# Kernel tuning notes

Measured on AMD Instinct MI355X. Metric: run time of the kernel, lower is better.

The kernel has to match this reference:

```python
"""Hybrid parallel-branch decoder block with adaLN conditioning.

Inputs:
  x : (BATCH, SEQ, D_MODEL) float32 residual stream
  c : (BATCH, D_MODEL) float32 per-sequence conditioning vector
  plus all learned parameters (leading DEPTH axis on per-layer tensors).
Output: (BATCH, SEQ, D_MODEL)

Per layer:
  mod = silu(c) W_ada + b_ada -> shift1, scale1, gate1, shift2, scale2, gate2
  h   = RMSNorm(x) * (1 + scale1) + shift1
  one combined input projection h W_in, columns partitioned into
    GLA  q, k, v, output gate, low-rank forget-gate down-projection
    FoX  q, k, v, per-head forget-gate logits
    two per-channel branch gates (one per branch)
  branch A: gated linear attention (chunked, data-dependent diagonal decay)
  branch B: forgetting attention (softmax + cumulative log-forget bias), 128-query blocks
  merged = sig(gA) * (o_A W_A) + sig(gB) * (o_B W_B);  x += gate1 * merged W_out
  x += gate2 * relu(h2 W_1)^2 W_2  with h2 = RMSNorm(x) * (1 + scale2) + shift2
Final RMSNorm.
"""
import math
import jax, jax.numpy as jnp
from jax import lax
import numpy as np

D_MODEL = 2048
BATCH = 8
SEQ = 2048
DEPTH = 1

GLA_HEADS = 4
GLA_DK = D_MODEL // 2
GLA_DV = D_MODEL
GLA_HK = GLA_DK // GLA_HEADS
GLA_HV = GLA_DV // GLA_HEADS
GLA_RANK = 16
GLA_TAU = 16.0
GLA_CHUNK = 64
FOX_HEADS = 16
FOX_HD = D_MODEL // FOX_HEADS
FOX_BLOCK = 128
FOX_W = FOX_HEADS * FOX_HD
D_FF = 4 * D_MODEL
N_MOD = 6
EPS = 1e-6

IN_SIZES = (GLA_DK, GLA_DK, GLA_DV, GLA_DV, GLA_RANK,
            FOX_W, FOX_W, FOX_W, FOX_HEADS,
            D_MODEL, D_MODEL)
D_IN = 2 * GLA_DK + 2 * GLA_DV + GLA_RANK + 3 * FOX_W + FOX_HEADS + 2 * D_MODEL


def _split_points():
    return [int(v) for v in np.cumsum(np.array(IN_SIZES))[:-1]]


def rms_norm(x, g):
    xf = x.astype(jnp.float32)
    y = xf * lax.rsqrt(jnp.mean(xf * xf, axis=-1, keepdims=True) + EPS)
    return (y * g.astype(jnp.float32)).astype(x.dtype)


def to_heads(t, n):
    b, s, _ = t.shape
    return t.reshape(b, s, n, -1).transpose(0, 2, 1, 3)


def merge_heads(t):
    b, h, s, d = t.shape
    return t.transpose(0, 2, 1, 3).reshape(b, s, h * d)


def gla_chunked(q, k, v, log_a):
    """S_t = diag(a_t) S_{t-1} + k_t^T v_t ; o_t = q_t S_t.
    q, k, log_a: (B, H, S, dk); v: (B, H, S, dv). Chunked over GLA_CHUNK positions."""
    B, H, S, dk = q.shape
    dv = v.shape[-1]
    n_chunks = S // GLA_CHUNK

    def chunks(t):
        return t.astype(jnp.float32).reshape(B, H, n_chunks, GLA_CHUNK, t.shape[-1]).transpose(2, 0, 1, 3, 4)

    causal = jnp.tril(jnp.ones((GLA_CHUNK, GLA_CHUNK), dtype=bool))

    def step(state, inp):
        qc, kc, vc, lac = inp
        b = jnp.cumsum(lac, axis=-2)
        b_last = b[..., -1:, :]
        q_dec = qc * jnp.exp(b)
        attn = jnp.einsum('bhtd,bhsd->bhts', q_dec, kc * jnp.exp(-b))
        attn = jnp.where(causal, attn, 0.0)
        o = jnp.einsum('bhts,bhsv->bhtv', attn, vc) + jnp.einsum('bhtd,bhdv->bhtv', q_dec, state)
        k_dec = kc * jnp.exp(b_last - b)
        state = state * jnp.swapaxes(jnp.exp(b_last), -1, -2) + jnp.einsum('bhsd,bhsv->bhdv', k_dec, vc)
        return state, o

    state0 = jnp.zeros((B, H, dk, dv), jnp.float32)
    _, o = lax.scan(step, state0, (chunks(q), chunks(k), chunks(v), chunks(log_a)))
    return o.transpose(1, 2, 0, 3, 4).reshape(B, H, S, dv).astype(v.dtype)


def forgetting_attention(q, k, v, log_f):
    """logit[t,s] = q_t.k_s / sqrt(d) + sum_{s<j<=t} log f_j, causal softmax.
    q, k, v: (B, H, S, d); log_f: (B, H, S) float32. Swept in FOX_BLOCK-query blocks,
    each block reading only its causal key prefix."""
    S = q.shape[2]
    scale = 1.0 / math.sqrt(q.shape[-1])
    cum = jnp.cumsum(log_f, axis=-1)
    outs = []
    for i in range(S // FOX_BLOCK):
        q0, end = i * FOX_BLOCK, (i + 1) * FOX_BLOCK
        qb = q[:, :, q0:end]
        kb, vb = k[:, :, :end], v[:, :, :end]
        s = jnp.einsum('bhtd,bhsd->bhts', qb, kb).astype(jnp.float32) * scale
        s = s + cum[:, :, q0:end, None] - cum[:, :, None, :end]
        qpos = jnp.arange(q0, end)[:, None]
        kpos = jnp.arange(end)[None, :]
        s = jnp.where(kpos <= qpos, s, -jnp.inf)
        p = jax.nn.softmax(s, axis=-1).astype(v.dtype)
        outs.append(jnp.einsum('bhts,bhsd->bhtd', p, vb))
    return jnp.concatenate(outs, axis=2)


def setup_inputs(seed: int = 0) -> dict:
    key = jax.random.key(seed)
    ks = jax.random.split(key, 20)
    f32 = jnp.float32
    nrm = lambda k, shape, s: jax.random.normal(k, shape, f32) * s
    D = D_MODEL
    return {
        "x": nrm(ks[0], (BATCH, SEQ, D), 1.0),
        "c": nrm(ks[1], (BATCH, D), 1.0),
        "w_ada": nrm(ks[2], (DEPTH, D, N_MOD * D), 0.5 * D ** -0.5),
        "b_ada": nrm(ks[3], (DEPTH, N_MOD * D), 0.01),
        "g_norm1": 1.0 + nrm(ks[4], (DEPTH, D), 0.05),
        "w_in": nrm(ks[5], (DEPTH, D, D_IN), D ** -0.5),
        "w_gla_a_up": nrm(ks[6], (DEPTH, GLA_RANK, GLA_DK), GLA_RANK ** -0.5),
        "b_gla_a": 1.0 + nrm(ks[7], (DEPTH, GLA_DK), 0.5),
        "g_gla_out": 1.0 + nrm(ks[8], (DEPTH, GLA_HV), 0.05),
        "b_fox_f": 2.0 + nrm(ks[9], (DEPTH, FOX_HEADS), 1.0),
        "w_proj_gla": nrm(ks[10], (DEPTH, GLA_DV, D), GLA_DV ** -0.5),
        "w_proj_fox": nrm(ks[11], (DEPTH, FOX_W, D), FOX_W ** -0.5),
        "w_out": nrm(ks[12], (DEPTH, D, D), D ** -0.5),
        "g_norm2": 1.0 + nrm(ks[13], (DEPTH, D), 0.05),
        "w_ff1": nrm(ks[14], (DEPTH, D, D_FF), D ** -0.5),
        "w_ff2": nrm(ks[15], (DEPTH, D_FF, D), D_FF ** -0.5),
        "g_final": 1.0 + nrm(ks[16], (D,), 0.05),
    }


def reference(x, c, w_ada, b_ada, g_norm1, w_in, w_gla_a_up, b_gla_a, g_gla_out, b_fox_f,
              w_proj_gla, w_proj_fox, w_out, g_norm2, w_ff1, w_ff2, g_final):
    cond = jax.nn.silu(c)
    split_pts = _split_points()
    for l in range(DEPTH):
        mod = (cond @ w_ada[l] + b_ada[l])[:, None, :]
        shift1, scale1, gate1, shift2, scale2, gate2 = jnp.split(mod, N_MOD, axis=-1)

        h = rms_norm(x, g_norm1[l]) * (1.0 + scale1) + shift1
        proj = h @ w_in[l]
        (gq, gk, gv, gg, ga_low, fq, fk, fv, f_logit, gate_a, gate_b) = jnp.split(proj, split_pts, axis=-1)

        log_a = jax.nn.log_sigmoid((ga_low @ w_gla_a_up[l] + b_gla_a[l]).astype(jnp.float32)) / GLA_TAU
        o_a = gla_chunked(to_heads(gq * (GLA_HK ** -0.5), GLA_HEADS), to_heads(gk, GLA_HEADS),
                          to_heads(gv, GLA_HEADS), to_heads(log_a, GLA_HEADS))
        o_a = merge_heads(rms_norm(o_a, g_gla_out[l])) * jax.nn.silu(gg)

        log_f = jax.nn.log_sigmoid((f_logit + b_fox_f[l]).astype(jnp.float32)).transpose(0, 2, 1)
        o_b = merge_heads(forgetting_attention(to_heads(fq, FOX_HEADS), to_heads(fk, FOX_HEADS),
                                               to_heads(fv, FOX_HEADS), log_f))

        merged = jax.nn.sigmoid(gate_a) * (o_a @ w_proj_gla[l]) + jax.nn.sigmoid(gate_b) * (o_b @ w_proj_fox[l])
        x = x + gate1 * (merged @ w_out[l])

        h2 = rms_norm(x, g_norm2[l]) * (1.0 + scale2) + shift2
        x = x + gate2 * (jnp.square(jax.nn.relu(h2 @ w_ff1[l])) @ w_ff2[l])
    return rms_norm(x, g_final)
```

## Files before the change

### kernel.hip

```cpp
#include <hip/hip_runtime.h>
#include <hip/hip_cooperative_groups.h>
#include <cstdio>
#include <cstdint>
namespace cg = cooperative_groups;
namespace pg8 {
#define PG8_LAS __attribute__((address_space(3)))
typedef unsigned short bf16_t;
typedef short bf16x8 __attribute__((ext_vector_type(8)));
typedef float f32x4 __attribute__((ext_vector_type(4)));
typedef unsigned u32x4 __attribute__((ext_vector_type(4)));
constexpr int BM = 256, BK = 64, HALF = 128, HTB = HALF * BK * 2  , STAGE_BYTES = 8 * HTB, NXCD = 8, WGM = 4;

__host__ __device__ __forceinline__ int lds_byte(int r, int c) { const int st = (r >> 4) * 2 + (c >> 5), rr = r & 15, cc = c & 31, ob = rr * 64 + cc * 2; return st * 1024 + (ob ^ (((ob >> 9) & 1) << 5)); }
__host__ __device__ __forceinline__ void stage_rc(int b, int& R, int& C) { const int st = b / 1024, sb = b % 1024, swz = sb ^ (((sb >> 9) & 1) << 5); R = (st >> 1) * 16 + swz / 64; C = (st & 1) * 32 + (swz % 64) / 2; }
__host__ __device__ __forceinline__ int perm32(int rho) { const int n = rho >> 4, i = rho & 15; return 8 * (i >> 2) + 4 * n + (i & 3); }

struct Unit { int pm, pn, z; };
struct Gemm { const bf16_t* A; const bf16_t* Bt; int M, N, K; const bf16_t* A2; const bf16_t* Bt2; };

struct StaticOrder {
    int nM, nN, nwg, G, c, wgm;
    __host__ __device__ void init(int M, int N, int G_, int c_, int wgm_ = WGM) { nM = M / BM; nN = N / BM; nwg = nM * nN; G = G_; c = c_; wgm = wgm_; }
    __host__ __device__ bool next(int i, Unit& u) const {
        const long L = (long)i * G + c; if (L >= nwg) return false;
// ... 68 lines not shown
    }
    for (;;) {
        const bool has_next = S.next(ui + 1, nxt);
        const char* nA = has_next ? (const char*)(nxt.z ? g.A2 : g.A) + (size_t)nxt.pm * tstep : cA; const char* nB = has_next ? (const char*)(nxt.z ? g.Bt2 : g.Bt) + (size_t)nxt.pn * tstep : cB;
        for (int t = 0; t < nt; t += 2) {
            const bool last = (t == nt - 2);
            const char* a1 = cA + (size_t)(t + 1) * kstep;
            const char* a2 = last ? nA : cA + (size_t)(t + 2) * kstep; const char* b2 = last ? nB : cB + (size_t)(t + 2) * kstep;
            const char* a3 = a2 + kstep; const char* b3 = b2 + kstep;
            if (last && has_next) S.a_ready(nxt);
            if constexpr (SP2) {
            PG8_LDB(B0, 0, 0); PG8_LDB(B1, 0, 1); PG8_SCHED; PG8_LDA(At, 0, 0); PG8_STAGE(PG8_SA(1, 1), a1 + hstep, voffA);
            PG8_WAIT_V(8); PG8_WAIT_L(0); PG8_BAR; PG8_MMA(0, 0, At, B0); PG8_MMA(0, 1, At, B1); PG8_BAR; PG8_SCHED;
            PG8_LDA(At, 0, 1); PG8_STAGE(PG8_SB(0, 0), b2, voffB); PG8_STAGE(PG8_SB(0, 1), b2 + hstep, voffB); PG8_STAGE(PG8_SA(0, 0), a2, voffA);
            PG8_WAIT_V(8); PG8_WAIT_L(0); PG8_BAR; PG8_MMA(1, 0, At, B0); PG8_MMA(1, 1, At, B1); PG8_BAR; PG8_SCHED;
            PG8_LDB(B0, 1, 0); PG8_LDB(B1, 1, 1); PG8_SCHED; PG8_LDA(At, 1, 0); PG8_STAGE(PG8_SA(0, 1), a2 + hstep, voffA);
            PG8_WAIT_V(8); PG8_WAIT_L(0); PG8_BAR; PG8_MMA(0, 0, At, B0); PG8_MMA(0, 1, At, B1); PG8_BAR; PG8_SCHED;
            PG8_LDA(At, 1, 1); PG8_STAGE(PG8_SB(1, 0), b3, voffB); PG8_STAGE(PG8_SB(1, 1), b3 + hstep, voffB); PG8_STAGE(PG8_SA(1, 0), a3, voffA);
            PG8_WAIT_V(8); PG8_WAIT_L(0); PG8_BAR; PG8_MMA(1, 0, At, B0); PG8_MMA(1, 1, At, B1); PG8_BAR; PG8_SCHED;
            } else {
            PG8_LDB(B0, 0, 0); PG8_SCHED; PG8_LDA(At, 0, 0); PG8_STAGE(PG8_SA(1, 1), a1 + hstep, voffA);
            PG8_WAIT_L(8); PG8_BAR; PG8_WAIT_L(0); PG8_MMA(0, 0, At, B0); PG8_BAR; PG8_SCHED;
            PG8_LDB(B1, 0, 1); PG8_STAGE(PG8_SB(0, 0), b2, voffB);
            PG8_BAR; PG8_WAIT_L(0); PG8_MMA(0, 1, At, B1); PG8_BAR;
            PG8_LDA(At, 0, 1); PG8_STAGE(PG8_SA(0, 0), a2, voffA);
            PG8_BAR; PG8_WAIT_L(0); PG8_MMA(1, 0, At, B0); PG8_BAR; PG8_SCHED;
            PG8_STAGE(PG8_SB(0, 1), b2 + hstep, voffB);
            PG8_WAIT_V(6); PG8_BAR; PG8_MMA(1, 1, At, B1); PG8_BAR;
            PG8_LDB(B0, 1, 0); PG8_SCHED; PG8_LDA(At, 1, 0); PG8_STAGE(PG8_SA(0, 1), a2 + hstep, voffA);
            PG8_WAIT_L(8); PG8_BAR; PG8_WAIT_L(0); PG8_MMA(0, 0, At, B0); PG8_BAR; PG8_SCHED;
            PG8_LDB(B1, 1, 1); PG8_STAGE(PG8_SB(1, 0), b3, voffB);
            PG8_BAR; PG8_WAIT_L(0); PG8_MMA(0, 1, At, B1); PG8_BAR;
            PG8_LDA(At, 1, 1); PG8_STAGE(PG8_SA(1, 0), a3, voffA);
            PG8_BAR; PG8_WAIT_L(0); PG8_MMA(1, 0, At, B0); PG8_BAR; PG8_SCHED;
            PG8_STAGE(PG8_SB(1, 1), b3 + hstep, voffB);
            PG8_WAIT_V(6); PG8_BAR; PG8_MMA(1, 1, At, B1); PG8_BAR;
            }
        }
        if constexpr (ALIGN_EPI) { if (wr == 0) PG8_BAR; }
        if constexpr (!Epi::AFTER_DRAIN) { if constexpr (Epi::DUAL || Epi::MUT) E.dual(acc, cur, wr, wc, fr, fq); else E(acc, cur, wr, wc, fr, fq); S.done(cur); }
        if (!has_next) break;
        if (!(Epi::DUAL && cur.z == 0))
#pragma unroll
        for (int a = 0; a < 2; ++a)
#pragma unroll
            for (int b = 0; b < 2; ++b)
#pragma unroll
                for (int m = 0; m < 4; ++m)
#pragma unroll
                    for (int n = 0; n < 2; ++n) acc[a][b][m][n] = (f32x4){0.f, 0.f, 0.f, 0.f};
        cur = nxt; cA = nA; cB = nB; ++ui;
        if constexpr (ALIGN_EPI) { if (wr == 1) PG8_BAR; }
    }
    PG8_WAIT_V(0);
    if constexpr (!ALIGN_EPI) { if (wr == 0) PG8_BAR; }
    PG8_BAR;
    if constexpr (Epi::AFTER_DRAIN) { E.fused(acc, cur, wr, wc, fr, fq, lds, wid, lane); S.done(cur); }
#undef PG8_SA
#undef PG8_SB
#undef PG8_STAGE
#undef PG8_LDA
#undef PG8_LDB
#undef PG8_MMA
#undef PG8_WAIT_V
#undef PG8_WAIT_L
#undef PG8_BAR
#undef PG8_SCHED
}
}

#define LAS __attribute__((address_space(3)))
typedef unsigned short bf16;
typedef float f32x4 __attribute__((ext_vector_type(4)));
typedef float f32x2 __attribute__((ext_vector_type(2)));
typedef short bf16x8 __attribute__((ext_vector_type(8)));
typedef short s16x4 __attribute__((ext_vector_type(4)));
typedef unsigned u32x4 __attribute__((ext_vector_type(4)));
typedef unsigned u32x2 __attribute__((ext_vector_type(2)));

constexpr int DM = 2048, NB = 8, SEQ = 2048, MT = NB * SEQ, DIN = 16416, DFF = 8192, NMOD = 6 * DM;
constexpr int N1A = 12288, N1B = 4096;
constexpr float EPS = 1e-6f;
constexpr size_t MiB = 1u << 20;
constexpr size_t WS_MODP = 0, WS_WINLO = 12 * MiB, WS_OA = 0, WS_WINHI = 64 * MiB, WS_MOD = 80 * MiB, WS_SMALL = 81 * MiB, WS_CTL = 83 * MiB, WS_ROWSS = 83 * MiB + 65536, WS_PCNT = 83 * MiB + 196608;
constexpr size_t WS_WA = 84 * MiB, WS_WB = 92 * MiB, WS_WO = 100 * MiB;
constexpr size_t WS_GQ = 108 * MiB, WS_GK = 140 * MiB, WS_GVT = 172 * MiB, WS_GG = 236 * MiB, WS_FQ = 300 * MiB, WS_FK = 364 * MiB, WS_FVT = 428 * MiB, WS_KDTG = 492 * MiB, WS_EBLG = 524 * MiB, WS_CUMG = 525 * MiB, WS_END = 526 * MiB;
constexpr size_t WS_SGA = 108 * MiB, WS_SGB = 300 * MiB, WS_W1 = 172 * MiB, WS_W2 = 204 * MiB, WS_T = 364 * MiB, WS_MG = 236 * MiB, WS_H2 = 108 * MiB, WS_U = 236 * MiB, WS_X2B = 108 * MiB, WS_X1B = 0;
constexpr int LDS_BYTES = 150 * 1024;

struct Args { const float* in[17]; float* out; unsigned char* ws; };

__device__ __forceinline__ unsigned f2bf(float f) { unsigned u = __builtin_bit_cast(unsigned, f); return (u + 0x7fffu + ((u >> 16) & 1u)) >> 16; }
typedef __bf16 bf16x2_t __attribute__((ext_vector_type(2)));
__device__ __forceinline__ unsigned pk2(float lo, float hi) { const f32x2 v = {lo, hi}; const bf16x2_t b = __builtin_convertvector(v, bf16x2_t); return __builtin_bit_cast(unsigned, b); }
__device__ __forceinline__ float bf2f(unsigned short v) { return __builtin_bit_cast(float, (unsigned)v << 16); }
__device__ __forceinline__ float bflo(unsigned w) { return __builtin_bit_cast(float, w << 16); }
__device__ __forceinline__ float bfhi(unsigned w) { return __builtin_bit_cast(float, w & 0xffff0000u); }
__device__ __forceinline__ float shx(float v, int o, int lane) { return __builtin_bit_cast(float, __builtin_amdgcn_ds_bpermute((lane ^ o) << 2, __builtin_bit_cast(int, v))); }
__device__ __forceinline__ float wave_sum(float v, int lane) {
#pragma unroll
    for (int o = 1; o < 64; o <<= 1) v += shx(v, o, lane);
    return v;
}
__device__ __forceinline__ float logsig(float z) { return fminf(z, 0.f) - __logf(1.f + __expf(-fabsf(z))); }
__device__ __forceinline__ float sigmoidf_(float z) { return __builtin_amdgcn_rcpf(1.f + __expf(-z)); }
template <int CTRL> __device__ __forceinline__ unsigned dppu(unsigned x) { return (unsigned)__builtin_amdgcn_mov_dpp((int)x, CTRL, 0xF, 0xF, true); }
template <int CTRL> __device__ __forceinline__ float dppx(float x) { return __builtin_bit_cast(float, __builtin_amdgcn_mov_dpp(__builtin_bit_cast(int, x), CTRL, 0xF, 0xF, true)); }
#define LDS_WAIT() asm volatile("s_waitcnt lgkmcnt(0)" ::: "memory")

struct EpiProj {
    static constexpr bool PERM = true, AFTER_DRAIN = false, DUAL = false, MUT = false;
    unsigned char* ws;
    __device__ __forceinline__ void operator()(const f32x4 (&acc)[2][2][4][2], const pg8::Unit& u, int wr, int wc, int fr, int fq) const {
        const int pn = u.pn, row0 = u.pm * 256 + wr * 64 + fr, cin = wc * 32 + 8 * fq;
        if (pn == 48) {
            if (wc == 0) { float* S = (float*)(ws + WS_SMALL);
#pragma unroll
                for (int ai = 0; ai < 2; ++ai)
#pragma unroll
                    for (int m = 0; m < 4; ++m) { float* p = S + (size_t)(row0 + ai * 128 + m * 16) * 32 + 8 * fq; *(f32x4*)p = acc[ai][0][m][0]; *(f32x4*)(p + 4) = acc[ai][0][m][1]; } }
            return;
        }
        const bool tr = (pn >= 8 && pn < 16) || pn >= 40;
        if (!tr) {
            bf16* base; int ld, c0;
            if (pn < 4) { base = (bf16*)(ws + WS_GQ); ld = 1024; c0 = pn * 256; }
            else if (pn < 8) { base = (bf16*)(ws + WS_GK); ld = 1024; c0 = (pn - 4) * 256; }
            else if (pn < 24) { base = (bf16*)(ws + WS_GG); ld = 2048; c0 = (pn - 16) * 256; }
            else if (pn < 32) { base = (bf16*)(ws + WS_FQ); ld = 2048; c0 = (pn - 24) * 256; }
            else { base = (bf16*)(ws + WS_FK); ld = 2048; c0 = (pn - 32) * 256; }
#pragma unroll
            for (int ai = 0; ai < 2; ++ai)
#pragma unroll
                for (int m = 0; m < 4; ++m) { bf16* rp = base + (size_t)(row0 + ai * 128 + m * 16) * ld + c0 + cin;
#pragma unroll
                    for (int bj = 0; bj < 2; ++bj) { const f32x4 v0 = acc[ai][bj][m][0], v1 = acc[ai][bj][m][1];
                        u32x4 w; w.x = pk2(v0[0], v0[1]); w.y = pk2(v0[2], v0[3]); w.z = pk2(v1[0], v1[1]); w.w = pk2(v1[2], v1[3]);
                        *(u32x4*)(rp + bj * 128) = w; } }
        } else {
            bf16* base = (bf16*)(ws + (pn < 16 ? WS_GVT : WS_FVT)); const int c0 = (pn < 16 ? pn - 8 : pn - 40) * 256;
            const int b = (u.pm * 256) / SEQ, blk0 = ((u.pm * 256) % SEQ) / 64 + wr, jq = fr & 3;
            const bool b0 = (jq & 1) != 0, b1 = (jq & 2) != 0;
            const int sn = 16 * jq + 4 * (fr >> 2); const int s = pn < 16 ? sn : ((sn & ~31) | (((sn >> 2) & 3) << 3) | (((sn >> 4) & 1) << 2));
            bf16* bb = base + (((size_t)b * 32 + blk0) * DM + c0 + cin) * 64 + s;
#pragma unroll
            for (int ai = 0; ai < 2; ++ai)
#pragma unroll
                for (int bj = 0; bj < 2; ++bj)
#pragma unroll
                    for (int n = 0; n < 2; ++n) { unsigned wx[4], wy[4];
#pragma unroll
                        for (int m = 0; m < 4; ++m) { float r0 = acc[ai][bj][m][n][0], r1 = acc[ai][bj][m][n][1], r2 = acc[ai][bj][m][n][2], r3 = acc[ai][bj][m][n][3];
                            { const float x = b0 ? r0 : r1, y = dppx<0xB1>(x); if (b0) r0 = y; else r1 = y; }
                            { const float x = b0 ? r2 : r3, y = dppx<0xB1>(x); if (b0) r2 = y; else r3 = y; }
                            { const float x = b1 ? r0 : r2, y = dppx<0x4E>(x); if (b1) r0 = y; else r2 = y; }
                            { const float x = b1 ? r1 : r3, y = dppx<0x4E>(x); if (b1) r1 = y; else r3 = y; }
                            wx[m] = pk2(r0, r1); wy[m] = pk2(r2, r3); }
                        { const unsigned x = b0 ? wx[0] : wx[1], y = dppu<0xB1>(x); if (b0) wx[0] = y; else wx[1] = y; }
                        { const unsigned x = b0 ? wx[2] : wx[3], y = dppu<0xB1>(x); if (b0) wx[2] = y; else wx[3] = y; }
                        { const unsigned x = b1 ? wx[0] : wx[2], y = dppu<0x4E>(x); if (b1) wx[0] = y; else wx[2] = y; }
                        { const unsigned x = b1 ? wx[1] : wx[3], y = dppu<0x4E>(x); if (b1) wx[1] = y; else wx[3] = y; }
                        { const unsigned x = b0 ? wy[0] : wy[1], y = dppu<0xB1>(x); if (b0) wy[0] = y; else wy[1] = y; }
                        { const unsigned x = b0 ? wy[2] : wy[3], y = dppu<0xB1>(x); if (b0) wy[2] = y; else wy[3] = y; }
                        { const unsigned x = b1 ? wy[0] : wy[2], y = dppu<0x4E>(x); if (b1) wy[0] = y; else wy[2] = y; }
                        { const unsigned x = b1 ? wy[1] : wy[3], y = dppu<0x4E>(x); if (b1) wy[1] = y; else wy[3] = y; }
#pragma unroll
                        for (int mc = 0; mc < 4; ++mc) { u32x2 w; w.x = wx[mc]; w.y = wy[mc];
// ... 65 lines not shown
    static constexpr bool PERM = true, AFTER_DRAIN = false, DUAL = true, MUT = false;
    bf16* mg; const bf16* sga; const bf16* sgb;
    __device__ __forceinline__ void dual(f32x4 (&acc)[2][2][4][2], const pg8::Unit& u, int wr, int wc, int fr, int fq) const {
        const int row0 = u.pm * 256 + wr * 64 + fr, col0 = u.pn * 256 + wc * 32 + 8 * fq; const bool first = (u.z == 0);
#pragma unroll
        for (int aq = 0; aq < 4; ++aq) { const int ai = aq >> 1, mh = aq & 1;
            u32x4 ga[2][2], gbv[2][2];
#pragma unroll
            for (int m2 = 0; m2 < 2; ++m2) { const size_t row = (size_t)(row0 + ai * 128 + (2 * mh + m2) * 16);
#pragma unroll
                for (int bj = 0; bj < 2; ++bj) { const int col = col0 + bj * 128; gbv[m2][bj] = *(const u32x4*)(sgb + row * 2048 + col); if (first) ga[m2][bj] = *(const u32x4*)(sga + row * 2048 + col); else ga[m2][bj] = (u32x4){0u, 0u, 0u, 0u}; } }
            __builtin_amdgcn_sched_barrier(0);
#pragma unroll
            for (int m2 = 0; m2 < 2; ++m2) { const int m = 2 * mh + m2; const size_t row = (size_t)(row0 + ai * 128 + m * 16);
#pragma unroll
                for (int bj = 0; bj < 2; ++bj) { const u32x4 gB = gbv[m2][bj], gA = ga[m2][bj]; const int col = col0 + bj * 128;
                    f32x4 b0 = {bflo(gB.x), bfhi(gB.x), bflo(gB.y), bfhi(gB.y)}, b1 = {bflo(gB.z), bfhi(gB.z), bflo(gB.w), bfhi(gB.w)};
#pragma unroll
                    for (int e = 0; e < 4; ++e) { b0[e] = fmaxf(b0[e], 1e-30f); b1[e] = fmaxf(b1[e], 1e-30f); }
                    if (first) {
                        const f32x4 a0 = {bflo(gA.x), bfhi(gA.x), bflo(gA.y), bfhi(gA.y)}, a1 = {bflo(gA.z), bfhi(gA.z), bflo(gA.w), bfhi(gA.w)};
#pragma unroll
                        for (int e = 0; e < 4; ++e) { acc[ai][bj][m][0][e] *= a0[e] / b0[e]; acc[ai][bj][m][1][e] *= a1[e] / b1[e]; }
                    } else {
                        const f32x4 v0 = acc[ai][bj][m][0] * b0, v1 = acc[ai][bj][m][1] * b1;
                        u32x4 w; w.x = pk2(v0[0], v0[1]); w.y = pk2(v0[2], v0[3]); w.z = pk2(v1[0], v1[1]); w.w = pk2(v1[2], v1[3]);
                        *(u32x4*)(mg + row * 2048 + col) = w; } } }
            __builtin_amdgcn_sched_barrier(0); }
    }
    __device__ __forceinline__ void operator()(const f32x4 (&)[2][2][4][2], const pg8::Unit&, int, int, int, int) const {}
};

struct EpiFinal {
    static constexpr bool PERM = true, AFTER_DRAIN = false, DUAL = false, MUT = true;
    float* out; const bf16* x1b; const float* gate; const float* gfin; float* rowss; unsigned* pcnt; LAS float* scr;
    __device__ __forceinline__ void dual(f32x4 (&acc)[2][2][4][2], const pg8::Unit& u, int wr, int wc, int fr, int fq) const {
        const int row0 = u.pm * 256 + wr * 64 + fr, col0 = u.pn * 256 + wc * 32 + 8 * fq, lane = fr + 16 * fq;
        f32x4 g0[2], g1[2];
        { const float* gp = gate + (size_t)((u.pm * 256) / SEQ) * NMOD + col0;
#pragma unroll
          for (int bj = 0; bj < 2; ++bj) { g0[bj] = *(const f32x4*)(gp + bj * 128); g1[bj] = *(const f32x4*)(gp + bj * 128 + 4); } }
        float ssq[2][4];
#pragma unroll
        for (int aq = 0; aq < 4; ++aq) { const int ai = aq >> 1, mh = aq & 1; u32x4 gw[2][2];
#pragma unroll
            for (int m2 = 0; m2 < 2; ++m2)
#pragma unroll
                for (int bj = 0; bj < 2; ++bj) gw[m2][bj] = *(const u32x4*)(x1b + (size_t)(row0 + ai * 128 + (2 * mh + m2) * 16) * 2048 + col0 + bj * 128);
            __builtin_amdgcn_sched_barrier(0);
#pragma unroll
            for (int m2 = 0; m2 < 2; ++m2) { const int m = 2 * mh + m2; float ss = 0.f;
#pragma unroll
                for (int bj = 0; bj < 2; ++bj) { const u32x4 g = gw[m2][bj];
                    const f32x4 x0 = {bflo(g.x), bfhi(g.x), bflo(g.y), bfhi(g.y)}, x1 = {bflo(g.z), bfhi(g.z), bflo(g.w), bfhi(g.w)};
                    const f32x4 v0 = x0 + g0[bj] * acc[ai][bj][m][0], v1 = x1 + g1[bj] * acc[ai][bj][m][1];
                    acc[ai][bj][m][0] = v0; acc[ai][bj][m][1] = v1;
                    ss += (v0[0] * v0[0] + v0[1] * v0[1]) + (v0[2] * v0[2] + v0[3] * v0[3]) + (v1[0] * v1[0] + v1[1] * v1[1]) + (v1[2] * v1[2] + v1[3] * v1[3]); }
                ss += shx(ss, 16, lane); ss += shx(ss, 32, lane); ssq[ai][m] = ss; }
            __builtin_amdgcn_sched_barrier(0); }
        if (fq == 0) {
#pragma unroll
            for (int ai = 0; ai < 2; ++ai)
#pragma unroll
                for (int m = 0; m < 4; ++m) scr[(wr * 64 + ai * 128 + m * 16 + fr) * 4 + wc] = ssq[ai][m]; }
        asm volatile("s_waitcnt lgkmcnt(0)" ::: "memory"); __builtin_amdgcn_s_barrier(); asm volatile("" ::: "memory");
        const int tid = (wr * 4 + wc) * 64 + lane;
        if (tid < 256) { const f32x4 q4 = *(const LAS f32x4*)(scr + tid * 4);
            __hip_atomic_fetch_add(rowss + u.pm * 256 + tid, (q4[0] + q4[1]) + (q4[2] + q4[3]), __ATOMIC_RELAXED, __HIP_MEMORY_SCOPE_AGENT); }
        asm volatile("s_waitcnt vmcnt(0) lgkmcnt(0)" ::: "memory"); __builtin_amdgcn_s_barrier(); asm volatile("" ::: "memory");
        unsigned* pc = pcnt + 64 * u.pm;
        if (tid == 0) __hip_atomic_fetch_add(pc, 1u, __ATOMIC_RELAXED, __HIP_MEMORY_SCOPE_AGENT);
        { unsigned spins = 0; while (__hip_atomic_load(pc, __ATOMIC_RELAXED, __HIP_MEMORY_SCOPE_AGENT) < 8u) { __builtin_amdgcn_s_sleep(2); if (++spins > (1u << 20)) break; } }
        asm volatile("" ::: "memory");
#pragma unroll
        for (int ai = 0; ai < 2; ++ai)
#pragma unroll
            for (int m = 0; m < 4; ++m) { const size_t row = (size_t)(row0 + ai * 128 + m * 16);
                const float tot = __hip_atomic_load(rowss + row, __ATOMIC_RELAXED, __HIP_MEMORY_SCOPE_AGENT);
                const float rstd = rsqrtf(tot * (1.f / DM) + EPS);
#pragma unroll
                for (int bj = 0; bj < 2; ++bj) { const int col = col0 + bj * 128; const f32x4 f0 = *(const f32x4*)(gfin + col), f1 = *(const f32x4*)(gfin + col + 4);
                    float* op = out + row * 2048 + col;
                    *(f32x4*)op = acc[ai][bj][m][0] * rstd * f0; *(f32x4*)(op + 4) = acc[ai][bj][m][1] * rstd * f1; } }
    }
    __device__ __forceinline__ void operator()(const f32x4 (&)[2][2][4][2], const pg8::Unit&, int, int, int, int) const {}
};
__device__ __forceinline__ int my_lane() { int l; asm volatile("v_mbcnt_lo_u32_b32 %0, -1, 0\n\tv_mbcnt_hi_u32_b32 %0, -1, %0" : "=v"(l)); return l; }

__device__ __forceinline__ void tr_item(const float* W, int ldw, int k0, int srccol, bf16* WT, int K, int dstrow0, LAS float* scr, int lane) {
    const int kr = lane >> 4, c4 = lane & 15;
    f32x4 v[16];
#pragma unroll
    for (int i = 0; i < 16; ++i) v[i] = srccol >= 0 ? *(const f32x4*)(W + (size_t)(k0 + kr + 4 * i) * ldw + srccol) : (f32x4){0.f, 0.f, 0.f, 0.f};
#pragma unroll
    for (int i = 0; i < 16; ++i) { LAS float* p = scr + (kr + 4 * i) * 65 + 4 * c4; p[0] = v[i][0]; p[1] = v[i][1]; p[2] = v[i][2]; p[3] = v[i][3]; }
    LDS_WAIT(); asm volatile("" ::: "memory");
    const int c = lane & 7;
#pragma unroll
    for (int j = 0; j < 8; ++j) { const int n = (lane >> 3) + 8 * j; const LAS float* s = scr + (8 * c) * 65 + n;
        u32x4 o; o.x = pk2(s[0 * 65], s[1 * 65]); o.y = pk2(s[2 * 65], s[3 * 65]); o.z = pk2(s[4 * 65], s[5 * 65]); o.w = pk2(s[6 * 65], s[7 * 65]);
        *(u32x4*)(WT + (size_t)(dstrow0 + n) * K + k0 + 8 * c) = o; }
    LDS_WAIT(); asm volatile("" ::: "memory");
}
__device__ __forceinline__ void tr_plain(const float* W, int K, int N, bf16* WT, int item, LAS float* scr, int lane) {
    const int nblk = N / 64, kb = item / nblk, nb = item % nblk;
    tr_item(W, N, 64 * kb, 64 * nb + 4 * (lane & 15), WT, K, 64 * nb, scr, lane);
}
__device__ __forceinline__ void p0_phase(const Args& a, LAS unsigned char* lds, int gw, int NGW, int wave, int lane) {
    LAS float* scr = (LAS float*)(lds + wave * 16896);
    unsigned char* ws = a.ws;
    constexpr int NDB = 193 + 64, I_IN = 32 * NDB, I_SQ = 32 * 32;
    for (int it = gw; it < I_IN + 3 * I_SQ; it += NGW) {
        if (it < I_IN) {
            const int kb = it / NDB, db = it % NDB;
            int dstrow0; bf16* WT;
            if (db < 193) { dstrow0 = 64 * db; WT = (bf16*)(ws + WS_WINLO); } else { dstrow0 = 64 * (db - 193); WT = (bf16*)(ws + WS_WINHI); }
            const int d = (db < 193 ? 64 * db : 12544 + 64 * (db - 193)) + 4 * (lane & 15);
            int src;
            if (d < 6144) src = d; else if (d < 12288) src = d + 16; else if (d < 12304) src = 6144 + (d - 12288); else if (d < 12320) src = d; else if (d < 12544) src = -1; else src = d - 224;
            tr_item(a.in[5], DIN, 64 * kb, src, WT, DM, dstrow0, scr, lane);
        } else {
            int r = it - I_IN;
            if (r < I_SQ) tr_plain(a.in[10], DM, DM, (bf16*)(ws + WS_WA), r, scr, lane);
            else if (r < 2 * I_SQ) tr_plain(a.in[11], DM, DM, (bf16*)(ws + WS_WB), r - I_SQ, scr, lane);
            else tr_plain(a.in[12], DM, DM, (bf16*)(ws + WS_WO), r - 2 * I_SQ, scr, lane);
        }
    }
    { u32x4* z = (u32x4*)(ws + WS_WINLO + (size_t)12352 * DM * 2); const int n16 = 192 * DM * 2 / 16;
      for (int i = gw * 64 + lane; i < n16; i += NGW * 64) z[i] = (u32x4){0u, 0u, 0u, 0u}; }
    const float* c = a.in[1]; const float* wada = a.in[2]; float* modp = (float*)(ws + WS_MODP);
    for (int it = gw; it < 32 * 48; it += NGW) {
        const int kc = it / 48, nb = it % 48, k0 = kc * 64;
#pragma unroll
        for (int b = 0; b < 8; ++b) { const float v = c[b * DM + k0 + lane]; scr[b * 64 + lane] = v * sigmoidf_(v); }
        LDS_WAIT(); asm volatile("" ::: "memory");
        f32x4 acc[8];
#pragma unroll
        for (int b = 0; b < 8; ++b) acc[b] = (f32x4){0.f, 0.f, 0.f, 0.f};
        const float* wp = wada + (size_t)k0 * NMOD + nb * 256 + lane * 4;
#pragma unroll 8
        for (int kk = 0; kk < 64; ++kk) { const f32x4 w = *(const f32x4*)(wp + (size_t)kk * NMOD);
#pragma unroll
            for (int b = 0; b < 8; ++b) acc[b] += w * scr[b * 64 + kk]; }
#pragma unroll
        for (int b = 0; b < 8; ++b) *(f32x4*)(modp + (size_t)(kc * 8 + b) * NMOD + nb * 256 + lane * 4) = acc[b];
        LDS_WAIT(); asm volatile("" ::: "memory");
    }
}

struct RowRegs { f32x4 v[8]; };
__device__ __forceinline__ void row_load(RowRegs& R, const float* xrow, int lane) {
#pragma unroll
    for (int j = 0; j < 8; ++j) R.v[j] = *(const f32x4*)(xrow + (j * 64 + lane) * 4);
}
__device__ __forceinline__ void row_load_b16(RowRegs& R, const bf16* xrow, int lane) {
#pragma unroll
    for (int j = 0; j < 4; ++j) { const u32x4 w = *(const u32x4*)(xrow + (j * 64 + lane) * 8);
        R.v[2 * j] = (f32x4){bflo(w.x), bfhi(w.x), bflo(w.y), bfhi(w.y)}; R.v[2 * j + 1] = (f32x4){bflo(w.z), bfhi(w.z), bflo(w.w), bfhi(w.w)}; }
}
template <bool SRC16> __device__ __forceinline__ int row_col(int j, int lane) { return SRC16 ? ((j >> 1) * 64 + lane) * 8 + (j & 1) * 4 : (j * 64 + lane) * 4; }
template <class SC, bool SRC16 = false>
__device__ __forceinline__ void norm_finish_bf16(const RowRegs& R, const float* g, SC scp, SC shp, bf16* orow, int lane) {
    float ss = 0.f;
#pragma unroll
    for (int j = 0; j < 8; ++j) ss += (R.v[j][0] * R.v[j][0] + R.v[j][1] * R.v[j][1]) + (R.v[j][2] * R.v[j][2] + R.v[j][3] * R.v[j][3]);
    const float rstd = rsqrtf(wave_sum(ss, lane) * (1.f / DM) + EPS);
// ... 401 lines not shown
            __builtin_amdgcn_fence(__ATOMIC_RELEASE, "agent");
            asm volatile("s_waitcnt vmcnt(0)" ::: "memory");
            const unsigned og = xb_add(&bar[XB_TOP], 1u);
            const unsigned tg = og / nx;
            if (og + 1u == (tg + 1u) * nx) xb_add(&bar[XB_TOPGEN], 1u);
            else XB_SPIN(xb_ld(&bar[XB_TOPGEN]) == tg, bar);
            __builtin_amdgcn_fence(__ATOMIC_ACQUIRE, "agent");
            xb_add(&bar[XB_XGEN(b.x)], 1u);
            asm volatile("s_waitcnt vmcnt(0)" ::: "memory");
        } else {
            XB_SPIN(xb_ld(&bar[XB_XGEN(b.x)]) == gen, bar);
            __builtin_amdgcn_fence(__ATOMIC_ACQUIRE, "agent");
            asm volatile("s_waitcnt vmcnt(0)" ::: "memory");
        }
    }
    __syncthreads();
}

#define WGM_G1A 4
#define WGM_G1B 4
#define WGM_DUAL 4
#define WGM_G3 4
#define WGM_G4 4
#define WGM_G5 4
#define REP_P0 1
#define REP_G1A 1
#define REP_GLA 1
#define REP_FOX 1
#define REP_G4 1
#define REP_G3 1
#define REP_P1 1
#define REP_P7 1
#define REP_G1B 1
#define REP_G2A 1
#define REP_G2B 1
__global__ void __launch_bounds__(512, 2) hybrid_fwd(Args a) {
    extern __shared__ __attribute__((aligned(16))) unsigned char lds_raw[];
    LAS unsigned char* lds = (LAS unsigned char*)lds_raw;
    cg::grid_group grid = cg::this_grid();
    const int G = gridDim.x, NGW = G * 8;
    const int wave0 = __builtin_amdgcn_readfirstlane((int)(threadIdx.x >> 6));
#define MYTID() (wave0 * 64 + my_lane())
    unsigned* barw = (unsigned*)(a.ws + WS_CTL);
    volatile LAS unsigned* MISC = (volatile LAS unsigned*)(lds + LDS_BYTES - 64);
    { const int t0 = MYTID(); if (t0 < 16) MISC[t0] = 0u;
      if (blockIdx.x == 0) for (int i = t0; i < XCD_BAR_WORDS; i += 512) barw[i] = 0u; }
    __syncthreads();
#define FRESH() int tid = MYTID(); asm volatile("" : "+v"(tid)); const int lane = tid & 63, wave = __builtin_amdgcn_readfirstlane(tid >> 6), gw = blockIdx.x * 8 + wave; (void)lane; (void)gw
    unsigned char* ws = a.ws;
    const float* MOD = (const float*)(ws + WS_MOD);

    for (int rep = 0; rep < REP_P0; ++rep) { FRESH(); p0_phase(a, lds, gw, NGW, wave, lane); __syncthreads(); }
    grid.sync();
    const XcdBarrier xbar = xcd_barrier_post(barw, MISC, MYTID());
#define GRID_BAR() do { unsigned long long bp_ = (unsigned long long)(a.ws + WS_CTL); asm volatile("" : "+s"(bp_)); XcdBarrier xb_ = xbar; xb_.bar = (unsigned*)bp_; xcd_barrier(xb_, MYTID()); } while (0)
    for (int rep = 0; rep < REP_P1; ++rep) { FRESH(); p1_phase(a, lds, tid, wave, lane); }
    GRID_BAR();
    for (int rep = 0; rep < REP_G1A; ++rep) {
        pg8::Gemm g{(const bf16*)a.out, (const bf16*)(ws + WS_WINLO), MT, N1A, DM, nullptr, nullptr}; pg8::StaticOrder S; S.init(MT, N1A, G, (int)blockIdx.x, WGM_G1A);
        EpiProj E{ws};
        pg8::gemm_phase<EpiProj, pg8::StaticOrder, true, true>(lds, g, S, E, MYTID());
    }
    GRID_BAR();
    { FRESH(); for (int it = blockIdx.x; it < 1024; it += G) gla_prep_unit(a, lds, it, tid);
      __syncthreads();
      for (int it = blockIdx.x; it < 128; it += G) cum_item(a, lds, it, tid, wave, lane); }
    GRID_BAR();
    int vb = (int)blockIdx.x;
    if (G == 256) { bool even = true;
        for (unsigned j = 0; j < 8; ++j) even = even && (xb_ld(&barw[XB_XCNT(j)]) == 32u);
        const unsigned xr = MISC[2];
        vb = (even && xbar.x < 8u && xr < 32u) ? (int)(xbar.x * 32u + xr) : (int)((blockIdx.x & 7) * 32 + (blockIdx.x >> 3)); }
    vb = __builtin_amdgcn_readfirstlane(vb);
    for (int rep = 0; rep < REP_GLA; ++rep)
    for (int it = vb; it < 256; it += G) { FRESH(); gla_item(a, lds, it, tid, wave, lane); }
    for (int rep = 0; rep < REP_FOX; ++rep)
    for (int it = vb; it < 512; it += G) { FRESH(); fox_item(a, lds, it, tid, wave, lane); }
    GRID_BAR();
    {
        FRESH();
        for (int row = gw; row < MT; row += NGW) fix_row(a, row, lane);
        LAS float* scr = (LAS float*)(lds + wave * 16896);
        for (int it = gw; it < 32 * 128; it += NGW) tr_plain(a.in[14], DM, DFF, (bf16*)(ws + WS_W1), it, scr, lane);
        __syncthreads();
        pg8::Gemm g{(const bf16*)a.out, (const bf16*)(ws + WS_WINHI), MT, N1B, DM, nullptr, nullptr}; pg8::StaticOrder S; S.init(MT, N1B, G, (int)blockIdx.x, WGM_G1B);
        EpiGen<0> E{(bf16*)(ws + WS_SGA), 2048, nullptr, nullptr, nullptr, nullptr, nullptr};
        for (int rep = 0; rep < REP_G1B; ++rep) pg8::gemm_phase<EpiGen<0>, pg8::StaticOrder, true, true>(lds, g, S, E, MYTID());
    }
    GRID_BAR();
    {
        pg8::DualOrder S; S.init(MT, DM, G, (int)blockIdx.x, WGM_DUAL);
        pg8::Gemm g{(const bf16*)(ws + WS_OA), (const bf16*)(ws + WS_WA), MT, DM, DM, (const bf16*)((unsigned char*)a.out + 64 * MiB), (const bf16*)(ws + WS_WB)};
        EpiDual E{(bf16*)(ws + WS_MG), (const bf16*)(ws + WS_SGA), (const bf16*)(ws + WS_SGB)};
        pg8::gemm_phase<EpiDual, pg8::DualOrder, true, true>(lds, g, S, E, MYTID());
    }
    GRID_BAR();
    for (int rep = 0; rep < REP_G3; ++rep) {
        pg8::Gemm g{(const bf16*)(ws + WS_MG), (const bf16*)(ws + WS_WO), MT, DM, DM, nullptr, nullptr}; pg8::StaticOrder S; S.init(MT, DM, G, (int)blockIdx.x, WGM_G3);
        EpiGen<5> E{(bf16*)(ws + WS_X1B), 2048, nullptr, nullptr, a.in[0], nullptr, MOD + 2 * DM};
        pg8::gemm_phase<EpiGen<5>, pg8::StaticOrder, true, true>(lds, g, S, E, MYTID());
    }
    GRID_BAR();
    for (int rep = 0; rep < REP_P7; ++rep) {
        FRESH();
        bf16* H2 = (bf16*)(ws + WS_H2);
        for (int row = 2 * gw; row < MT; row += 2 * NGW) { const float* mb = MOD + (size_t)(row / SEQ) * NMOD; RowRegs R0, R1;
            row_load_b16(R0, (const bf16*)(ws + WS_X1B) + (size_t)row * DM, lane); row_load_b16(R1, (const bf16*)(ws + WS_X1B) + (size_t)(row + 1) * DM, lane);
            norm_finish_bf16<const float*, true>(R0, a.in[13], mb + 4 * DM, mb + 3 * DM, H2 + (size_t)row * DM, lane);
            norm_finish_bf16<const float*, true>(R1, a.in[13], mb + 4 * DM, mb + 3 * DM, H2 + (size_t)(row + 1) * DM, lane); }
        { unsigned* z = (unsigned*)(ws + WS_ROWSS); for (int i = gw * 64 + lane; i < (196608 - 65536 + 16384) / 4; i += NGW * 64) z[i] = 0u; }
        LAS float* scr = (LAS float*)(lds + wave * 16896);
        for (int it = gw; it < 128 * 32; it += NGW) tr_plain(a.in[15], DFF, DM, (bf16*)(ws + WS_W2), it, scr, lane);
        __syncthreads();
    }
    GRID_BAR();
    for (int rep = 0; rep < REP_G4; ++rep) {
        pg8::Gemm g{(const bf16*)(ws + WS_H2), (const bf16*)(ws + WS_W1), MT, DFF, DM, nullptr, nullptr}; pg8::StaticOrder S; S.init(MT, DFF, G, (int)blockIdx.x, WGM_G4);
        EpiGen<4> E{(bf16*)(ws + WS_U), DFF, nullptr, nullptr, nullptr, nullptr, nullptr};
        pg8::gemm_phase<EpiGen<4>, pg8::StaticOrder, true, true>(lds, g, S, E, MYTID());
    }
    GRID_BAR();
    {
        pg8::Gemm g{(const bf16*)(ws + WS_U), (const bf16*)(ws + WS_W2), MT, DM, DFF, nullptr, nullptr}; pg8::StaticOrder S; S.init(MT, DM, G, (int)blockIdx.x, WGM_G5);
        if (G == 256) {
            EpiFinal E{a.out, (const bf16*)(ws + WS_X1B), MOD + 5 * DM, a.in[16], (float*)(ws + WS_ROWSS), (unsigned*)(ws + WS_PCNT), (LAS float*)(lds + 131072)};
            pg8::gemm_phase<EpiFinal, pg8::StaticOrder, true, true>(lds, g, S, E, MYTID());
        } else {
            EpiGen<6> E{(bf16*)(ws + WS_X2B), 2048, (const bf16*)(ws + WS_X1B), nullptr, nullptr, nullptr, MOD + 5 * DM};
            pg8::gemm_phase<EpiGen<6>, pg8::StaticOrder, true, true>(lds, g, S, E, MYTID());
        }
    }
    if (G != 256) {
        GRID_BAR();
        { FRESH(); for (int row = 2 * gw; row < MT; row += 2 * NGW) { RowRegs R0, R1; const bf16* X2B = (const bf16*)(ws + WS_X2B); row_load_b16(R0, X2B + (size_t)row * DM, lane); row_load_b16(R1, X2B + (size_t)(row + 1) * DM, lane);
            final_finish(R0, a.out + (size_t)row * DM, a.in[16], lane); final_finish(R1, a.out + (size_t)(row + 1) * DM, a.in[16], lane); } }
    }
}

extern "C" void kernel_launch(void* const* d_in, const int* in_sizes, int n_in, void* d_out, int out_size, void* d_ws, size_t ws_size, hipStream_t stream) {
    static int grid = 0;
    if (grid == 0) {
        if (n_in != 17 || out_size != MT * DM || ws_size < WS_END) { fprintf(stderr, "kernel_launch: unexpected shapes (n_in %d out %d ws %zu)\n", n_in, out_size, ws_size); grid = -1; return; }
        int dev = 0, cus = 0, per_cu = 0;
        (void)hipGetDevice(&dev); (void)hipDeviceGetAttribute(&cus, hipDeviceAttributeMultiprocessorCount, dev);
        (void)hipFuncSetAttribute((const void*)hybrid_fwd, hipFuncAttributeMaxDynamicSharedMemorySize, LDS_BYTES);
        (void)hipOccupancyMaxActiveBlocksPerMultiprocessor(&per_cu, (const void*)hybrid_fwd, 512, LDS_BYTES);
        if (per_cu < 1) { fprintf(stderr, "kernel_launch: occupancy query says %d blocks per CU\n", per_cu); per_cu = 1; }
        (void)hipGetLastError();
        grid = cus > 0 ? cus : 256;
    }
    if (grid < 0) return;
    Args a{};
    for (int i = 0; i < 17; ++i) a.in[i] = (const float*)d_in[i];
    a.out = (float*)d_out; a.ws = (unsigned char*)d_ws;
    void* args[] = {&a};
    hipError_t e = hipLaunchCooperativeKernel((const void*)hybrid_fwd, dim3(grid), dim3(512), args, LDS_BYTES, stream);
    if (e != hipSuccess) fprintf(stderr, "cooperative launch failed: %s (grid %d)\n", hipGetErrorString(e), grid);
}
```

Baseline: 2.821 ms.

## Fuse second RMSNorm and adaLN modulation into output-projection GEMM epilogue

Adds an EpiMid epilogue to the W_out GEMM. It applies the gated residual, accumulates per-row sum of squares across column tiles with atomics and a per-row-block counter spin-wait, then writes the normalized, modulated h2 directly. This removes the separate row-norm pass and one grid barrier when the grid has 256 blocks. The W2 transpose and the counter zeroing move earlier, into the phase 1 prologue. The cost is an intra-GEMM spin wait that assumes all 8 column tiles of a row block are co-resident, plus extra register pressure in the epilogue.

```diff
diff --git a/kernel.hip b/kernel.hip
--- a/kernel.hip
+++ b/kernel.hip
@@ -174,7 +174,7 @@
 constexpr int N1A = 12288, N1B = 4096;
 constexpr float EPS = 1e-6f;
 constexpr size_t MiB = 1u << 20;
-constexpr size_t WS_MODP = 0, WS_WINLO = 12 * MiB, WS_OA = 0, WS_WINHI = 64 * MiB, WS_MOD = 80 * MiB, WS_SMALL = 81 * MiB, WS_CTL = 83 * MiB, WS_ROWSS = 83 * MiB + 65536, WS_PCNT = 83 * MiB + 196608;
+constexpr size_t WS_MODP = 0, WS_WINLO = 12 * MiB, WS_OA = 0, WS_WINHI = 64 * MiB, WS_MOD = 80 * MiB, WS_SMALL = 81 * MiB, WS_CTL = 83 * MiB, WS_ROWSS = 83 * MiB + 65536, WS_PCNT = 83 * MiB + 196608, WS_ROWSS2 = 83 * MiB + 131072, WS_PCNT2 = 83 * MiB + 212992;
 constexpr size_t WS_WA = 84 * MiB, WS_WB = 92 * MiB, WS_WO = 100 * MiB;
 constexpr size_t WS_GQ = 108 * MiB, WS_GK = 140 * MiB, WS_GVT = 172 * MiB, WS_GG = 236 * MiB, WS_FQ = 300 * MiB, WS_FK = 364 * MiB, WS_FVT = 428 * MiB, WS_KDTG = 492 * MiB, WS_EBLG = 524 * MiB, WS_CUMG = 525 * MiB, WS_END = 526 * MiB;
 constexpr size_t WS_SGA = 108 * MiB, WS_SGB = 300 * MiB, WS_W1 = 172 * MiB, WS_W2 = 204 * MiB, WS_T = 364 * MiB, WS_MG = 236 * MiB, WS_H2 = 108 * MiB, WS_U = 236 * MiB, WS_X2B = 108 * MiB, WS_X1B = 0;
@@ -406,6 +406,68 @@
                 for (int bj = 0; bj < 2; ++bj) { const int col = col0 + bj * 128; const f32x4 f0 = *(const f32x4*)(gfin + col), f1 = *(const f32x4*)(gfin + col + 4);
                     float* op = out + row * 2048 + col;
                     *(f32x4*)op = acc[ai][bj][m][0] * rstd * f0; *(f32x4*)(op + 4) = acc[ai][bj][m][1] * rstd * f1; } }
+    }
+    __device__ __forceinline__ void operator()(const f32x4 (&)[2][2][4][2], const pg8::Unit&, int, int, int, int) const {}
+};
+struct EpiMid {
+    static constexpr bool PERM = true, AFTER_DRAIN = false, DUAL = false, MUT = true;
+    bf16* x1b; bf16* h2; const float* xin; const float* mod; const float* g2; float* rowss; unsigned* pcnt; LAS float* scr;
+    __device__ __forceinline__ void dual(f32x4 (&acc)[2][2][4][2], const pg8::Unit& u, int wr, int wc, int fr, int fq) const {
+        const int row0 = u.pm * 256 + wr * 64 + fr, col0 = u.pn * 256 + wc * 32 + 8 * fq, lane = fr + 16 * fq;
+        const float* mb = mod + (size_t)((u.pm * 256) / SEQ) * NMOD;
+        f32x4 g0[2], g1[2];
+#pragma unroll
+        for (int bj = 0; bj < 2; ++bj) { g0[bj] = *(const f32x4*)(mb + 2 * DM + col0 + bj * 128); g1[bj] = *(const f32x4*)(mb + 2 * DM + col0 + bj * 128 + 4); }
+        float ssq[2][4];
+#pragma unroll
+        for (int aq = 0; aq < 4; ++aq) { const int ai = aq >> 1, mh = aq & 1; f32x4 p0[2][2], p1[2][2];
+#pragma unroll
+            for (int m2 = 0; m2 < 2; ++m2)
+#pragma unroll
+                for (int bj = 0; bj < 2; ++bj) { const float* xp = xin + (size_t)(row0 + ai * 128 + (2 * mh + m2) * 16) * 2048 + col0 + bj * 128; p0[m2][bj] = *(const f32x4*)xp; p1[m2][bj] = *(const f32x4*)(xp + 4); }
+            __builtin_amdgcn_sched_barrier(0);
+#pragma unroll
+            for (int m2 = 0; m2 < 2; ++m2) { const int m = 2 * mh + m2; float ss = 0.f; const size_t row = (size_t)(row0 + ai * 128 + m * 16);
+#pragma unroll
+                for (int bj = 0; bj < 2; ++bj) {
+                    const f32x4 v0 = p0[m2][bj] + g0[bj] * acc[ai][bj][m][0], v1 = p1[m2][bj] + g1[bj] * acc[ai][bj][m][1];
+                    acc[ai][bj][m][0] = v0; acc[ai][bj][m][1] = v1;
+                    ss += (v0[0] * v0[0] + v0[1] * v0[1]) + (v0[2] * v0[2] + v0[3] * v0[3]) + (v1[0] * v1[0] + v1[1] * v1[1]) + (v1[2] * v1[2] + v1[3] * v1[3]);
+                    u32x4 w; w.x = pk2(v0[0], v0[1]); w.y = pk2(v0[2], v0[3]); w.z = pk2(v1[0], v1[1]); w.w = pk2(v1[2], v1[3]);
+                    *(u32x4*)(x1b + row * 2048 + col0 + bj * 128) = w; }
+                ss += shx(ss, 16, lane); ss += shx(ss, 32, lane); ssq[ai][m] = ss; }
+            __builtin_amdgcn_sched_barrier(0); }
+        if (fq == 0) {
+#pragma unroll
+            for (int ai = 0; ai < 2; ++ai)
+#pragma unroll
+                for (int m = 0; m < 4; ++m) scr[(wr * 64 + ai * 128 + m * 16 + fr) * 4 + wc] = ssq[ai][m]; }
+        asm volatile("s_waitcnt lgkmcnt(0)" ::: "memory"); __builtin_amdgcn_s_barrier(); asm volatile("" ::: "memory");
+        const int tid = (wr * 4 + wc) * 64 + lane;
+        if (tid < 256) { const f32x4 q4 = *(const LAS f32x4*)(scr + tid * 4);
+            __hip_atomic_fetch_add(rowss + u.pm * 256 + tid, (q4[0] + q4[1]) + (q4[2] + q4[3]), __ATOMIC_RELAXED, __HIP_MEMORY_SCOPE_AGENT); }
+        asm volatile("s_waitcnt vmcnt(0) lgkmcnt(0)" ::: "memory"); __builtin_amdgcn_s_barrier(); asm volatile("" ::: "memory");
+        unsigned* pc = pcnt + 64 * u.pm;
+        if (tid == 0) __hip_atomic_fetch_add(pc, 1u, __ATOMIC_RELAXED, __HIP_MEMORY_SCOPE_AGENT);
+        { unsigned spins = 0; while (__hip_atomic_load(pc, __ATOMIC_RELAXED, __HIP_MEMORY_SCOPE_AGENT) < 8u) { __builtin_amdgcn_s_sleep(2); if (++spins > (1u << 20)) break; } }
+        asm volatile("" ::: "memory");
+        float rs[2][4];
+#pragma unroll
+        for (int ai = 0; ai < 2; ++ai)
+#pragma unroll
+            for (int m = 0; m < 4; ++m) rs[ai][m] = rsqrtf(__hip_atomic_load(rowss + row0 + ai * 128 + m * 16, __ATOMIC_RELAXED, __HIP_MEMORY_SCOPE_AGENT) * (1.f / DM) + EPS);
+#pragma unroll
+        for (int bj = 0; bj < 2; ++bj) { const int col = col0 + bj * 128;
+            const f32x4 ga = *(const f32x4*)(g2 + col), gb2 = *(const f32x4*)(g2 + col + 4);
+            f32x4 sa = *(const f32x4*)(mb + 4 * DM + col), sb = *(const f32x4*)(mb + 4 * DM + col + 4); const f32x4 ha = *(const f32x4*)(mb + 3 * DM + col), hb = *(const f32x4*)(mb + 3 * DM + col + 4);
+            sa = (sa + 1.f) * ga; sb = (sb + 1.f) * gb2;
+#pragma unroll
+            for (int ai = 0; ai < 2; ++ai)
+#pragma unroll
+                for (int m = 0; m < 4; ++m) { const size_t row = (size_t)(row0 + ai * 128 + m * 16); const float r = rs[ai][m];
+                    const f32x4 o0 = acc[ai][bj][m][0] * r * sa + ha, o1 = acc[ai][bj][m][1] * r * sb + hb;
+                    u32x4 w; w.x = pk2(o0[0], o0[1]); w.y = pk2(o0[2], o0[3]); w.z = pk2(o1[0], o1[1]); w.w = pk2(o1[2], o1[3]);
+                    *(u32x4*)(h2 + row * 2048 + col) = w; } }
     }
     __device__ __forceinline__ void operator()(const f32x4 (&)[2][2][4][2], const pg8::Unit&, int, int, int, int) const {}
 };
@@ -973,6 +1035,8 @@
         for (int row = gw; row < MT; row += NGW) fix_row(a, row, lane);
         LAS float* scr = (LAS float*)(lds + wave * 16896);
         for (int it = gw; it < 32 * 128; it += NGW) tr_plain(a.in[14], DM, DFF, (bf16*)(ws + WS_W1), it, scr, lane);
+        for (int it = gw; it < 128 * 32; it += NGW) tr_plain(a.in[15], DFF, DM, (bf16*)(ws + WS_W2), it, scr, lane);
+        { unsigned* z = (unsigned*)(ws + WS_ROWSS); for (int i = gw * 64 + lane; i < (229376 - 65536) / 4; i += NGW * 64) z[i] = 0u; }
         __syncthreads();
         pg8::Gemm g{(const bf16*)a.out, (const bf16*)(ws + WS_WINHI), MT, N1B, DM, nullptr, nullptr}; pg8::StaticOrder S; S.init(MT, N1B, G, (int)blockIdx.x, WGM_G1B);
         EpiGen<0> E{(bf16*)(ws + WS_SGA), 2048, nullptr, nullptr, nullptr, nullptr, nullptr};
@@ -988,23 +1052,25 @@
     GRID_BAR();
     for (int rep = 0; rep < REP_G3; ++rep) {
         pg8::Gemm g{(const bf16*)(ws + WS_MG), (const bf16*)(ws + WS_WO), MT, DM, DM, nullptr, nullptr}; pg8::StaticOrder S; S.init(MT, DM, G, (int)blockIdx.x, WGM_G3);
-        EpiGen<5> E{(bf16*)(ws + WS_X1B), 2048, nullptr, nullptr, a.in[0], nullptr, MOD + 2 * DM};
-        pg8::gemm_phase<EpiGen<5>, pg8::StaticOrder, true, true>(lds, g, S, E, MYTID());
+        if (G == 256) {
+            EpiMid E{(bf16*)(ws + WS_X1B), (bf16*)(ws + WS_H2), a.in[0], MOD, a.in[13], (float*)(ws + WS_ROWSS2), (unsigned*)(ws + WS_PCNT2), (LAS float*)(lds + 131072)};
+            pg8::gemm_phase<EpiMid, pg8::StaticOrder, true, true>(lds, g, S, E, MYTID());
+        } else {
+            EpiGen<5> E{(bf16*)(ws + WS_X1B), 2048, nullptr, nullptr, a.in[0], nullptr, MOD + 2 * DM};
+            pg8::gemm_phase<EpiGen<5>, pg8::StaticOrder, true, true>(lds, g, S, E, MYTID());
+        }
     }
     GRID_BAR();
-    for (int rep = 0; rep < REP_P7; ++rep) {
+    if (G != 256) {
         FRESH();
         bf16* H2 = (bf16*)(ws + WS_H2);
         for (int row = 2 * gw; row < MT; row += 2 * NGW) { const float* mb = MOD + (size_t)(row / SEQ) * NMOD; RowRegs R0, R1;
             row_load_b16(R0, (const bf16*)(ws + WS_X1B) + (size_t)row * DM, lane); row_load_b16(R1, (const bf16*)(ws + WS_X1B) + (size_t)(row + 1) * DM, lane);
             norm_finish_bf16<const float*, true>(R0, a.in[13], mb + 4 * DM, mb + 3 * DM, H2 + (size_t)row * DM, lane);
             norm_finish_bf16<const float*, true>(R1, a.in[13], mb + 4 * DM, mb + 3 * DM, H2 + (size_t)(row + 1) * DM, lane); }
-        { unsigned* z = (unsigned*)(ws + WS_ROWSS); for (int i = gw * 64 + lane; i < (196608 - 65536 + 16384) / 4; i += NGW * 64) z[i] = 0u; }
-        LAS float* scr = (LAS float*)(lds + wave * 16896);
-        for (int it = gw; it < 128 * 32; it += NGW) tr_plain(a.in[15], DFF, DM, (bf16*)(ws + WS_W2), it, scr, lane);
         __syncthreads();
-    }
-    GRID_BAR();
+        GRID_BAR();
+    }
     for (int rep = 0; rep < REP_G4; ++rep) {
         pg8::Gemm g{(const bf16*)(ws + WS_H2), (const bf16*)(ws + WS_W1), MT, DFF, DM, nullptr, nullptr}; pg8::StaticOrder S; S.init(MT, DFF, G, (int)blockIdx.x, WGM_G4);
         EpiGen<4> E{(bf16*)(ws + WS_U), DFF, nullptr, nullptr, nullptr, nullptr, nullptr};
```

After: 2.787 ms. Within noise of the previous version (-1.2%).
